# Optimization experiments

Hardware: AMD Instinct MI355X
Metric: run time of the kernel (lower is better)

The kernel has to match this reference:

```python
"""Two-layer interleaved hybrid decoder trunk (causal).

Layer 0: macaron half-step SwiGLU -> Griffin recurrent block (RG-LRU) -> macaron half-step SwiGLU.
Layer 1: macaron half-step SwiGLU -> LongNet-style mixture of dilated sliding-window attentions
         (QK-norm, shared T5 relative-position bias, groups merged by softmax denominators) -> half-step SwiGLU.
Input  x: (BATCH, SEQ, D_MODEL) float32.  Output: (BATCH, SEQ, D_MODEL).
"""
import math
import jax, jax.numpy as jnp
from jax import lax

D_MODEL = 1024
BATCH = 8
SEQ = 2048
DEPTH = 2

N_MIXERS = 2
N_A_LAYERS = (DEPTH + 1) // 2
N_B_LAYERS = DEPTH // 2
RMS_EPS = 1e-6

D_FF = 2816
FFN_RES = 0.5

D_RNN = 1280
N_RNN_BLOCKS = 10
RNN_BLOCK = D_RNN // N_RNN_BLOCKS
CONV_WIDTH = 4
LRU_C = 8.0

HEAD_DIM = 64
HEADS_PER_GROUP = D_MODEL // HEAD_DIM
DILATION_GROUPS = ((128, 1), (512, 4), (2048, 16))
N_GROUPS = len(DILATION_GROUPS)
N_ATT_HEADS = N_GROUPS * HEADS_PER_GROUP
QKV_WIDTH = 3 * N_ATT_HEADS * HEAD_DIM
ATT_OUT_WIDTH = HEADS_PER_GROUP * HEAD_DIM
N_BUCKETS = 32
MAX_DISTANCE = 2048


def rms_norm(x, g):
    xf = x.astype(jnp.float32)
    y = xf * lax.rsqrt(jnp.mean(xf * xf, axis=-1, keepdims=True) + RMS_EPS)
    return (y * g.astype(jnp.float32)).astype(x.dtype)


def swiglu(x, w_in, w_out):
    gate, up = jnp.split(x @ w_in, 2, axis=-1)
    return (jax.nn.silu(gate) * up) @ w_out


def rglru_mixer(x, w_in, conv_w, conv_b, w_a, b_a, w_x, b_x, lam, w_out):
    B, S, _ = x.shape
    gate, u = jnp.split(x @ w_in, 2, axis=-1)
    up = jnp.pad(u, ((0, 0), (CONV_WIDTH - 1, 0), (0, 0)))
    conv = conv_b
    for k in range(CONV_WIDTH):
        conv = conv + up[:, k:k + S] * conv_w[k]
    uf = conv.astype(jnp.float32)
    ub = uf.reshape(B, S, N_RNN_BLOCKS, RNN_BLOCK)
    r = jax.nn.sigmoid(jnp.einsum('bsnc,ncd->bsnd', ub, w_a.astype(jnp.float32)).reshape(B, S, D_RNN) + b_a.astype(jnp.float32))
    i = jax.nn.sigmoid(jnp.einsum('bsnc,ncd->bsnd', ub, w_x.astype(jnp.float32)).reshape(B, S, D_RNN) + b_x.astype(jnp.float32))
    log_a = -LRU_C * r * jax.nn.softplus(-lam.astype(jnp.float32))
    a = jnp.exp(log_a)
    b = jnp.sqrt(-jnp.expm1(2.0 * log_a)) * (i * uf)

    def combine(left, right):
        a1, b1 = left
        a2, b2 = right
        return a1 * a2, a2 * b1 + b2

    _, h = lax.associative_scan(combine, (a, b), axis=1)
    y = h.astype(x.dtype) * jax.nn.gelu(gate)
    return y @ w_out


def t5_causal_bucket(dist):
    max_exact = N_BUCKETS // 2
    n = jnp.maximum(dist, 0)
    nf = jnp.maximum(n, 1).astype(jnp.float32)
    large = max_exact + (jnp.log(nf / max_exact) / math.log(MAX_DISTANCE / max_exact) * (N_BUCKETS - max_exact)).astype(jnp.int32)
    large = jnp.minimum(large, N_BUCKETS - 1)
    return jnp.where(n < max_exact, n, large)


def dilated_group(q, k, v, bias_tbl, window, dilation):
    B, S, H, Dh = q.shape
    d = dilation
    blk = window // dilation
    span = d * blk
    Sp = ((S + span - 1) // span) * span
    pad = ((0, 0), (0, Sp - S), (0, 0), (0, 0))
    L = Sp // d
    nb = L // blk

    def to_sub(t):
        t = jnp.pad(t, pad).reshape(B, L, d, H, Dh).transpose(0, 2, 1, 3, 4)
        return t.reshape(B, d, nb, blk, H, Dh)

    def with_prev(t):
        prev = jnp.pad(t, ((0, 0), (0, 0), (1, 0), (0, 0), (0, 0), (0, 0)))[:, :, :-1]
        return jnp.concatenate([prev, t], axis=3)

    qs = to_sub(q).astype(jnp.float32)
    ks = with_prev(to_sub(k)).astype(jnp.float32)
    vs = with_prev(to_sub(v))
    scores = jnp.einsum('brnqhc,brnkhc->brnhqk', qs, ks) * (HEAD_DIM ** -0.5)

    qi = jnp.arange(blk)[:, None]
    kj = jnp.arange(2 * blk)[None, :]
    dist = qi - kj + blk
    band = (dist >= 0) & (dist <= blk)
    key_exists = (jnp.arange(nb)[:, None, None] > 0) | (kj[None] >= blk)
    mask = (band[None] & key_exists)[:, None]
    bias = bias_tbl.astype(jnp.float32)[t5_causal_bucket(dist * d)].transpose(2, 0, 1)
    scores = jnp.where(mask, scores + bias, -jnp.inf)
    lse = jax.nn.logsumexp(scores, axis=-1)
    p = jnp.exp(scores - lse[..., None])
    o = jnp.einsum('brnhqk,brnkhc->brnqhc', p, vs.astype(jnp.float32))
    o = o.reshape(B, d, L, H, Dh).transpose(0, 2, 1, 3, 4).reshape(B, Sp, H, Dh)[:, :S]
    lse = lse.transpose(0, 1, 2, 4, 3).reshape(B, d, L, H).transpose(0, 2, 1, 3).reshape(B, Sp, H)[:, :S]
    return o, lse


def dilated_attention(x, w_qkv, q_gain, k_gain, rel_bias, w_o):
    B, S, _ = x.shape
    qkv = (x @ w_qkv).reshape(B, S, 3, N_GROUPS, HEADS_PER_GROUP, HEAD_DIM)
    q = rms_norm(qkv[:, :, 0], q_gain)
    k = rms_norm(qkv[:, :, 1], k_gain)
    v = qkv[:, :, 2]
    outs, lses = [], []
    for g, (window, dilation) in enumerate(DILATION_GROUPS):
        tbl = rel_bias[:, g * HEADS_PER_GROUP:(g + 1) * HEADS_PER_GROUP]
        o, lse = dilated_group(q[:, :, g], k[:, :, g], v[:, :, g], tbl, window, dilation)
        outs.append(o)
        lses.append(lse)
    wts = jax.nn.softmax(jnp.stack(lses, axis=0), axis=0)
    o = jnp.einsum('gbsh,gbshc->bshc', wts, jnp.stack(outs, axis=0))
    return o.reshape(B, S, ATT_OUT_WIDTH).astype(x.dtype) @ w_o


def setup_inputs(seed: int = 0) -> dict:
    key = jax.random.key(seed)
    ks = jax.random.split(key, 24)
    nrm = jax.random.normal
    f32 = jnp.float32
    x = nrm(ks[0], (BATCH, SEQ, D_MODEL), f32)
    norm_g = 1.0 + 0.05 * nrm(ks[1], (DEPTH, 3, D_MODEL), f32)
    ffn_w_in = nrm(ks[2], (DEPTH, 2, D_MODEL, 2 * D_FF), f32) * D_MODEL ** -0.5
    ffn_w_out = nrm(ks[3], (DEPTH, 2, D_FF, D_MODEL), f32) * D_FF ** -0.5
    rnn_w_in = nrm(ks[4], (N_A_LAYERS, D_MODEL, 2 * D_RNN), f32) * D_MODEL ** -0.5
    rnn_conv_w = nrm(ks[5], (N_A_LAYERS, CONV_WIDTH, D_RNN), f32) * CONV_WIDTH ** -0.5
    rnn_conv_b = 0.02 * nrm(ks[6], (N_A_LAYERS, D_RNN), f32)
    rnn_w_a = nrm(ks[7], (N_A_LAYERS, N_RNN_BLOCKS, RNN_BLOCK, RNN_BLOCK), f32) * RNN_BLOCK ** -0.5
    rnn_b_a = 0.02 * nrm(ks[8], (N_A_LAYERS, D_RNN), f32)
    rnn_w_x = nrm(ks[9], (N_A_LAYERS, N_RNN_BLOCKS, RNN_BLOCK, RNN_BLOCK), f32) * RNN_BLOCK ** -0.5
    rnn_b_x = 0.02 * nrm(ks[10], (N_A_LAYERS, D_RNN), f32)
    a_c = jax.random.uniform(ks[11], (N_A_LAYERS, D_RNN), f32, 0.9, 0.999)
    a_base = a_c ** (1.0 / LRU_C)
    rnn_lambda = jnp.log(a_base) - jnp.log1p(-a_base)
    rnn_w_out = nrm(ks[12], (N_A_LAYERS, D_RNN, D_MODEL), f32) * D_RNN ** -0.5
    att_w_qkv = nrm(ks[13], (N_B_LAYERS, D_MODEL, QKV_WIDTH), f32) * D_MODEL ** -0.5
    att_q_gain = 1.0 + 0.05 * nrm(ks[14], (N_B_LAYERS, HEAD_DIM), f32)
    att_k_gain = 1.0 + 0.05 * nrm(ks[15], (N_B_LAYERS, HEAD_DIM), f32)
    att_w_o = nrm(ks[16], (N_B_LAYERS, ATT_OUT_WIDTH, D_MODEL), f32) * ATT_OUT_WIDTH ** -0.5
    rel_bias = 0.5 * nrm(ks[17], (N_BUCKETS, N_ATT_HEADS), f32)
    return {'x': x, 'norm_g': norm_g, 'ffn_w_in': ffn_w_in, 'ffn_w_out': ffn_w_out,
            'rnn_w_in': rnn_w_in, 'rnn_conv_w': rnn_conv_w, 'rnn_conv_b': rnn_conv_b,
            'rnn_w_a': rnn_w_a, 'rnn_b_a': rnn_b_a, 'rnn_w_x': rnn_w_x, 'rnn_b_x': rnn_b_x,
            'rnn_lambda': rnn_lambda, 'rnn_w_out': rnn_w_out,
            'att_w_qkv': att_w_qkv, 'att_q_gain': att_q_gain, 'att_k_gain': att_k_gain,
            'att_w_o': att_w_o, 'rel_bias': rel_bias}


def reference(x, norm_g, ffn_w_in, ffn_w_out, rnn_w_in, rnn_conv_w, rnn_conv_b,
              rnn_w_a, rnn_b_a, rnn_w_x, rnn_b_x, rnn_lambda, rnn_w_out,
              att_w_qkv, att_q_gain, att_k_gain, att_w_o, rel_bias):
    for layer in range(DEPTH):
        g = norm_g[layer]
        x = x + FFN_RES * swiglu(rms_norm(x, g[0]), ffn_w_in[layer, 0], ffn_w_out[layer, 0])
        h = rms_norm(x, g[1])
        j = layer // N_MIXERS
        if layer % N_MIXERS == 0:
            x = x + rglru_mixer(h, rnn_w_in[j], rnn_conv_w[j], rnn_conv_b[j], rnn_w_a[j], rnn_b_a[j],
                                rnn_w_x[j], rnn_b_x[j], rnn_lambda[j], rnn_w_out[j])
        else:
            x = x + dilated_attention(h, att_w_qkv[j], att_q_gain[j], att_k_gain[j], rel_bias, att_w_o[j])
        x = x + FFN_RES * swiglu(rms_norm(x, g[2]), ffn_w_in[layer, 1], ffn_w_out[layer, 1])
    return x
```

## Files before the change

### kernel.hip

```cpp
#include <hip/hip_runtime.h>
#include <cstdio>
#include <cstdint>

#ifndef SINGLE_LAUNCH
#define SINGLE_LAUNCH 1
#define DUP_MASK 0u
#define DUP_N 1
#define DUP_EXTRA_BARRIERS 0
#define DUP_SKIP_EPI 0
#endif

namespace pg8 {
#define PG8_LAS __attribute__((address_space(3)))
typedef unsigned short bf16_t;
typedef short bf16x8 __attribute__((ext_vector_type(8)));
typedef float f32x4 __attribute__((ext_vector_type(4)));
typedef unsigned u32x4 __attribute__((ext_vector_type(4)));
constexpr int BM = 256, BK = 64, HALF = 128, HTB = HALF * BK * 2, STAGE_BYTES = 8 * HTB, NXCD = 8, WGM = 8;

__host__ __device__ __forceinline__ int lds_byte(int r, int c) { const int st = (r >> 4) * 2 + (c >> 5), rr = r & 15, cc = c & 31, ob = rr * 64 + cc * 2; return st * 1024 + (ob ^ (((ob >> 9) & 1) << 5)); }
__host__ __device__ __forceinline__ void stage_rc(int b, int& R, int& C) { const int st = b / 1024, sb = b % 1024, swz = sb ^ (((sb >> 9) & 1) << 5); R = (st >> 1) * 16 + swz / 64; C = (st & 1) * 32 + (swz % 64) / 2; }
__host__ __device__ __forceinline__ int perm32(int rho) { const int n = rho >> 4, i = rho & 15; return 8 * (i >> 2) + 4 * n + (i & 3); }

struct Unit { int pm, pn; };
struct Gemm { const bf16_t* A; const bf16_t* Bt; int M, N, K; };

struct StaticOrder {
    int nM, nN, nwg, G, c;
    __host__ __device__ void init(int M, int N, int G_, int c_) { nM = M / BM; nN = N / BM; nwg = nM * nN; G = G_; c = c_; }
    __host__ __device__ bool next(int i, Unit& u) const {
        const long L = (long)i * G + c; if (L >= nwg) return false;
        int wgid = (int)L; { const int q = nwg / NXCD, r = nwg % NXCD, xcd = wgid % NXCD, off = wgid / NXCD; wgid = (xcd < r ? xcd * (q + 1) : r * (q + 1) + (xcd - r) * q) + off; }
        const int nig = WGM * nN, gid = wgid / nig, fm = gid * WGM, gsz = (nM - fm) < WGM ? (nM - fm) : WGM;
        u.pm = fm + ((wgid % nig) % gsz); u.pn = (wgid % nig) / gsz; return true;
    }
    __device__ __forceinline__ void a_ready(const Unit&) const {}
    __device__ __forceinline__ void done(const Unit&) const {}
};

__device__ __forceinline__ unsigned cvt_pk_bf16(float lo, float hi) { unsigned r; asm volatile("v_cvt_pk_bf16_f32 %0, %1, %2" : "=v"(r) : "v"(lo), "v"(hi)); return r; }

template <class Epi, class Sched, bool ALIGN_EPI = false, bool SP2 = false>
__device__ __forceinline__ void gemm_phase(PG8_LAS unsigned char* lds, const Gemm g, const Sched& S, const Epi& E) {
    int tid_ = threadIdx.x; asm volatile("" : "+v"(tid_));
    const int tid = tid_, wid = __builtin_amdgcn_readfirstlane(tid >> 6), lane = tid & 63, wr = wid >> 2, wc = wid & 3, fr = lane & 15, fq = lane >> 4;
    const int K = g.K, nt = K / BK;
    unsigned voffA[2], voffB[2];
#pragma unroll
    for (int i = 0; i < 2; ++i) { int R, C; stage_rc(tid * 16 + i * 8192, R, C); const int Rb = Epi::PERM ? ((R & ~31) + perm32(R & 31)) : R;
        voffA[i] = (unsigned)(R * K + C) * 2u; voffB[i] = (unsigned)(Rb * K + C) * 2u; }
    const size_t kstep = (size_t)(BK * 2);
    const size_t hstep = (size_t)HALF * K * 2;
    const size_t tstep = 2 * hstep;
    const unsigned ldsw = (unsigned)wid * 1024u;
    const int aoff = lds_byte(wr * 64 + fr, fq * 8), boff = lds_byte(wc * 32 + fr, fq * 8);
#define PG8_SA(b, h) (((b) * 2 + (h)) * HTB)
#define PG8_SB(b, h) ((4 + (b) * 2 + (h)) * HTB)
#define PG8_STAGE(bufoff, gbase, voff) do { _Pragma("unroll") for (int _i = 0; _i < 2; ++_i) \
        __builtin_amdgcn_global_load_lds((const unsigned*)((const char*)(gbase) + (voff)[_i]), (PG8_LAS unsigned*)(lds + (bufoff) + ldsw + _i * 8192), 16, 0, 0); } while (0)
#define PG8_LDA(dst, b, h) do { _Pragma("unroll") for (int m = 0; m < 4; ++m) _Pragma("unroll") for (int k = 0; k < 2; ++k) dst[m][k] = *(const PG8_LAS bf16x8*)(lds + PG8_SA(b, h) + aoff + m * 2048 + k * 1024); } while (0)
#define PG8_LDB(dst, b, h) do { _Pragma("unroll") for (int n = 0; n < 2; ++n) _Pragma("unroll") for (int k = 0; k < 2; ++k) dst[n][k] = *(const PG8_LAS bf16x8*)(lds + PG8_SB(b, h) + boff + n * 2048 + k * 1024); } while (0)
#define PG8_MMA(ai, bj, At, Bt) do { __builtin_amdgcn_s_setprio(1); _Pragma("unroll") for (int m = 0; m < 4; ++m) _Pragma("unroll") for (int n = 0; n < 2; ++n) _Pragma("unroll") for (int k = 0; k < 2; ++k) \
        acc[ai][bj][m][n] = __builtin_amdgcn_mfma_f32_16x16x32_bf16(Bt[n][k], At[m][k], acc[ai][bj][m][n], 0, 0, 0); __builtin_amdgcn_s_setprio(0); } while (0)
#define PG8_WAIT_V(n) asm volatile("s_waitcnt vmcnt(" #n ")" ::: "memory")
#define PG8_WAIT_L(n) asm volatile("s_waitcnt lgkmcnt(" #n ")" ::: "memory")
#define PG8_BAR __builtin_amdgcn_s_barrier()
#define PG8_SCHED __builtin_amdgcn_sched_barrier(0)
    Unit cur, nxt; int ui = 0;
    if (!S.next(0, cur)) return;
    f32x4 acc[2][2][4][2];
#pragma unroll
    for (int a = 0; a < 2; ++a)
#pragma unroll
        for (int b = 0; b < 2; ++b)
#pragma unroll
            for (int m = 0; m < 4; ++m)
#pragma unroll
                for (int n = 0; n < 2; ++n) acc[a][b][m][n] = (f32x4){0.f, 0.f, 0.f, 0.f};
    bf16x8 At[4][2], B0[2][2], B1[2][2];
    const char* cA = (const char*)g.A + (size_t)cur.pm * tstep; const char* cB = (const char*)g.Bt + (size_t)cur.pn * tstep;
    S.a_ready(cur);
    if constexpr (SP2) {
        PG8_STAGE(PG8_SB(0, 0), cB, voffB); PG8_STAGE(PG8_SB(0, 1), cB + hstep, voffB); PG8_STAGE(PG8_SA(0, 0), cA, voffA); PG8_STAGE(PG8_SA(0, 1), cA + hstep, voffA);
        if (wr == 1) PG8_BAR;
        PG8_WAIT_V(2); PG8_BAR;
        PG8_STAGE(PG8_SB(1, 0), cB + kstep, voffB); PG8_STAGE(PG8_SA(1, 0), cA + kstep, voffA); PG8_STAGE(PG8_SB(1, 1), cB + hstep + kstep, voffB);
        PG8_WAIT_V(6); PG8_BAR;
    } else {
        PG8_STAGE(PG8_SB(0, 0), cB, voffB); PG8_STAGE(PG8_SA(0, 0), cA, voffA); PG8_STAGE(PG8_SB(0, 1), cB + hstep, voffB); PG8_STAGE(PG8_SA(0, 1), cA + hstep, voffA);
        if (wr == 1) PG8_BAR;
        PG8_WAIT_V(4); PG8_BAR;
        PG8_STAGE(PG8_SB(1, 0), cB + kstep, voffB); PG8_STAGE(PG8_SA(1, 0), cA + kstep, voffA); PG8_STAGE(PG8_SB(1, 1), cB + hstep + kstep, voffB);
        PG8_WAIT_V(6); PG8_BAR;
    }
    for (;;) {
        const bool has_next = S.next(ui + 1, nxt);
        const char* nA = has_next ? (const char*)g.A + (size_t)nxt.pm * tstep : cA; const char* nB = has_next ? (const char*)g.Bt + (size_t)nxt.pn * tstep : cB;
        for (int t = 0; t < nt; t += 2) {
            const bool last = (t == nt - 2);
            const char* a1 = cA + (size_t)(t + 1) * kstep;
            const char* a2 = last ? nA : cA + (size_t)(t + 2) * kstep; const char* b2 = last ? nB : cB + (size_t)(t + 2) * kstep;
            const char* a3 = a2 + kstep; const char* b3 = b2 + kstep;
            if (last && has_next) S.a_ready(nxt);
            if constexpr (SP2) {
            PG8_LDB(B0, 0, 0); PG8_LDB(B1, 0, 1); PG8_SCHED; PG8_LDA(At, 0, 0); PG8_STAGE(PG8_SA(1, 1), a1 + hstep, voffA);
            PG8_WAIT_V(8); PG8_WAIT_L(0); PG8_BAR; PG8_MMA(0, 0, At, B0); PG8_MMA(0, 1, At, B1); PG8_BAR; PG8_SCHED;
            PG8_LDA(At, 0, 1); PG8_STAGE(PG8_SB(0, 0), b2, voffB); PG8_STAGE(PG8_SB(0, 1), b2 + hstep, voffB); PG8_STAGE(PG8_SA(0, 0), a2, voffA);
            PG8_WAIT_V(8); PG8_WAIT_L(0); PG8_BAR; PG8_MMA(1, 0, At, B0); PG8_MMA(1, 1, At, B1); PG8_BAR; PG8_SCHED;
            PG8_LDB(B0, 1, 0); PG8_LDB(B1, 1, 1); PG8_SCHED; PG8_LDA(At, 1, 0); PG8_STAGE(PG8_SA(0, 1), a2 + hstep, voffA);
            PG8_WAIT_V(8); PG8_WAIT_L(0); PG8_BAR; PG8_MMA(0, 0, At, B0); PG8_MMA(0, 1, At, B1); PG8_BAR; PG8_SCHED;
            PG8_LDA(At, 1, 1); PG8_STAGE(PG8_SB(1, 0), b3, voffB); PG8_STAGE(PG8_SB(1, 1), b3 + hstep, voffB); PG8_STAGE(PG8_SA(1, 0), a3, voffA);
            PG8_WAIT_V(8); PG8_WAIT_L(0); PG8_BAR; PG8_MMA(1, 0, At, B0); PG8_MMA(1, 1, At, B1); PG8_BAR; PG8_SCHED;
            } else {
            PG8_LDB(B0, 0, 0); PG8_SCHED; PG8_LDA(At, 0, 0); PG8_STAGE(PG8_SA(1, 1), a1 + hstep, voffA);
            PG8_WAIT_L(8); PG8_BAR; PG8_WAIT_L(0); PG8_MMA(0, 0, At, B0); PG8_BAR; PG8_SCHED;
            PG8_LDB(B1, 0, 1); PG8_STAGE(PG8_SB(0, 0), b2, voffB);
            PG8_BAR; PG8_WAIT_L(0); PG8_MMA(0, 1, At, B1); PG8_BAR;
            PG8_LDA(At, 0, 1); PG8_STAGE(PG8_SA(0, 0), a2, voffA);
            PG8_BAR; PG8_WAIT_L(0); PG8_MMA(1, 0, At, B0); PG8_BAR; PG8_SCHED;
            PG8_STAGE(PG8_SB(0, 1), b2 + hstep, voffB);
            PG8_WAIT_V(6); PG8_BAR; PG8_MMA(1, 1, At, B1); PG8_BAR;
            PG8_LDB(B0, 1, 0); PG8_SCHED; PG8_LDA(At, 1, 0); PG8_STAGE(PG8_SA(0, 1), a2 + hstep, voffA);
            PG8_WAIT_L(8); PG8_BAR; PG8_WAIT_L(0); PG8_MMA(0, 0, At, B0); PG8_BAR; PG8_SCHED;
            PG8_LDB(B1, 1, 1); PG8_STAGE(PG8_SB(1, 0), b3, voffB);
            PG8_BAR; PG8_WAIT_L(0); PG8_MMA(0, 1, At, B1); PG8_BAR;
            PG8_LDA(At, 1, 1); PG8_STAGE(PG8_SA(1, 0), a3, voffA);
            PG8_BAR; PG8_WAIT_L(0); PG8_MMA(1, 0, At, B0); PG8_BAR; PG8_SCHED;
            PG8_STAGE(PG8_SB(1, 1), b3 + hstep, voffB);
            PG8_WAIT_V(6); PG8_BAR; PG8_MMA(1, 1, At, B1); PG8_BAR;
            }
        }
        if constexpr (ALIGN_EPI) { if (wr == 0) PG8_BAR; }
        E(acc, cur, ui, wr, wc, fr, fq); S.done(cur);
        if (!has_next) break;
#pragma unroll
        for (int a = 0; a < 2; ++a)
#pragma unroll
            for (int b = 0; b < 2; ++b)
#pragma unroll
                for (int m = 0; m < 4; ++m)
#pragma unroll
                    for (int n = 0; n < 2; ++n) acc[a][b][m][n] = (f32x4){0.f, 0.f, 0.f, 0.f};
        cur = nxt; cA = nA; cB = nB; ++ui;
        if constexpr (ALIGN_EPI) { if (wr == 1) PG8_BAR; }
    }
    PG8_WAIT_V(0);
    if constexpr (!ALIGN_EPI) { if (wr == 0) PG8_BAR; }
    PG8_BAR;
#undef PG8_SA
#undef PG8_SB
#undef PG8_STAGE
#undef PG8_LDA
#undef PG8_LDB
#undef PG8_MMA
#undef PG8_WAIT_V
#undef PG8_WAIT_L
#undef PG8_BAR
#undef PG8_SCHED
}
}

constexpr int BATCH = 8, SEQ = 2048, D = 1024, M = BATCH * SEQ;
constexpr int FF = 2816, DRNN = 1280, NBLK = 10, RBLK = 128, CONVW = 4;
constexpr int NHEAD = 16, HD = 64, NGRP = 3, NQKV = 9216;
constexpr float RMS_EPS = 1e-6f;
constexpr float LOG2E = 1.4426950408889634f;
constexpr int NWAVES = 8;

typedef unsigned short bf16;
typedef unsigned v4u __attribute__((ext_vector_type(4)));
typedef unsigned v2u __attribute__((ext_vector_type(2)));
typedef float f32x4 __attribute__((ext_vector_type(4)));
#define GAS __attribute__((address_space(1)))
#define LAS __attribute__((address_space(3)))
typedef GAS unsigned gu32;
#define RLX_AGENT __ATOMIC_RELAXED, __HIP_MEMORY_SCOPE_AGENT
#define LDS_WAIT() asm volatile("s_waitcnt lgkmcnt(0)" ::: "memory")

constexpr size_t MiB = 1u << 20;
constexpr size_t WS_CTL = 0, CTL_ZERO_BYTES = 1 * MiB;
constexpr size_t WS_SSQ = 1 * MiB;
constexpr size_t WS_BIAS = 2 * MiB;
constexpr size_t WS_XB = 3 * MiB;
constexpr size_t WS_WO = 35 * MiB;
constexpr size_t WS_WQKV = 37 * MiB;
constexpr size_t WS_QKV = 55 * MiB;
constexpr size_t QKV_SLAB = (size_t)M * 1024 * 2;
constexpr size_t WS_LSE = 343 * MiB;
constexpr size_t WS_END = 346 * MiB;
constexpr size_t WS_WIN0 = 55 * MiB, WS_WOUT0 = 66 * MiB, WS_WIN1 = 72 * MiB, WS_WOUT1 = 83 * MiB, WS_WIN2 = 89 * MiB, WS_WOUT2 = 100 * MiB;
constexpr size_t WS_WRIN = 106 * MiB, WS_WROUT = 111 * MiB, WS_WA = 114 * MiB, WS_WX = 114 * MiB + 512 * 1024;
constexpr size_t WS_ACT = 115 * MiB;
constexpr size_t WS_G = 203 * MiB, WS_U = 243 * MiB, WS_Y = 283 * MiB;
constexpr size_t WS_ATT = WS_QKV + 3 * QKV_SLAB;
constexpr size_t WS_WIN3 = WS_QKV + 6 * QKV_SLAB, WS_WOUT3 = WS_WIN3 + 11 * MiB;
constexpr size_t WS_ACT3 = WS_QKV;
static_assert(WS_Y + (size_t)M * DRNN * 2 <= WS_LSE && WS_ACT + (size_t)M * FF * 2 <= WS_G && WS_WX + 327680 <= WS_ACT, "ws map");
static_assert(WS_QKV + 9 * QKV_SLAB == WS_LSE && WS_LSE + (size_t)3 * M * 16 * 4 <= WS_END, "ws map");
constexpr int CW_BAR = 4096;

constexpr int RING_BYTES = 131072, LDSCTL_OFF = RING_BYTES, MISC_OFF = LDSCTL_OFF + 320;
constexpr int RSTD_OFF = RING_BYTES + 1024, RSTD_MAX_UNITS = 9, GAIN_OFF = RSTD_OFF + RSTD_MAX_UNITS * 256 * 4;
constexpr int LDS_BYTES = 147456;
static_assert(GAIN_OFF + 512 <= LDS_BYTES, "LDS map");

#define XB_TMO      128
#define XB_XCNT(j)  (256  + 64 * (j))
#define XB_XSUB(j)  (1280 + 64 * (j))
#define XB_XGEN(j)  (2304 + 64 * (j))
#define XB_TOP      3328
#define XB_TOPGEN   3392
#define XCD_BAR_WORDS 3456
#define XB_SPIN_CAP (1u << 18)
__device__ __forceinline__ unsigned xb_ld(unsigned* p)              { return __hip_atomic_load(p, __ATOMIC_RELAXED, __HIP_MEMORY_SCOPE_AGENT); }
// ... 201 lines not shown
#pragma unroll
                for (int bj = 0; bj < 2; ++bj) {
                    const f32x4 a0 = v[bj][0] * gv[bj][0] * rn, a1 = v[bj][1] * gv[bj][1] * rn;
                    v4u w; w.x = pg8::cvt_pk_bf16(a0[0], a0[1]); w.y = pg8::cvt_pk_bf16(a0[2], a0[3]); w.z = pg8::cvt_pk_bf16(a1[0], a1[1]); w.w = pg8::cvt_pk_bf16(a1[2], a1[3]);
                    *(v4u*)(dst + 32 * bj) = w;
                }
            }
    }
};

struct Args { const float* in[18]; float* out; unsigned char* ws; int ph_lo, ph_hi; };
enum { I_X = 0, I_NORMG, I_FFN_WIN, I_FFN_WOUT, I_RNN_WIN, I_CONV_W, I_CONV_B, I_WA, I_BA, I_WX, I_BX, I_LAM, I_RNN_WOUT, I_WQKV, I_QGAIN, I_KGAIN, I_WO, I_RELB };

struct Ctx { LAS unsigned char* lds; int tid, lane, wave, G, vcu; unsigned char* ws; };

typedef short v4i16_t __attribute__((ext_vector_type(4)));
__device__ __forceinline__ v4i16_t vtr16(const LAS unsigned char* p) { return __builtin_amdgcn_ds_read_tr16_b64_v4i16((LAS v4i16_t*)p); }
enum { CM_NONE = 0, CM_FFN = 1, CM_QKV = 2 };
__device__ __forceinline__ int colmap(int mode, int vr) {
    if (mode == CM_FFN) { const int pn = vr >> 8, w = vr & 255; return (w >> 7) * FF + 128 * pn + (w & 127); }
    if (mode == CM_QKV) { const int pn = vr >> 8, w = vr & 255, bj = w >> 7, wc = (w >> 5) & 3, j = w & 31; return 256 * pn + 64 * wc + 32 * bj + j; }
    return vr;
}
__device__ __forceinline__ void transpose_item(const float* W, int K, int N, const float* gvec, bf16* WT, int mode, LAS unsigned char* scr, int item, int lane) {
    const int nblk = N / 64, kb = item / nblk, nb = item - kb * nblk, k0 = 64 * kb, vr0 = 64 * nb;
    const int col4 = lane & 15, rsub = lane >> 4, nsrc = colmap(mode, vr0 + 32 * (col4 >> 3)) + (col4 & 7) * 4;
    const float* src = W + (size_t)(k0 + rsub) * N + nsrc;
    f32x4 w[16];
#pragma unroll
    for (int i = 0; i < 16; ++i) w[i] = *(const GAS f32x4*)(src + (size_t)(4 * i) * N);
    if (gvec) {
#pragma unroll
        for (int i = 0; i < 16; ++i) w[i] = w[i] * gvec[k0 + 4 * i + rsub];
    }
#pragma unroll
    for (int i = 0; i < 16; ++i) { v2u p; p.x = pg8::cvt_pk_bf16(w[i][0], w[i][1]); p.y = pg8::cvt_pk_bf16(w[i][2], w[i][3]);
        *(LAS v2u*)(scr + (col4 >> 3) * 4096 + (4 * i + rsub) * 64 + (col4 & 7) * 8) = p; }
    const int q = (lane & 15) >> 2, p4 = lane & 3, gidx = lane >> 4;
#pragma unroll
    for (int r = 0; r < 8; ++r) { const int nb16 = r >> 1, kh = r & 1, kbase = 32 * kh + 8 * gidx;
        const LAS unsigned char* a = scr + (nb16 >> 1) * 4096 + (kbase + q) * 64 + ((nb16 & 1) * 16 + 4 * p4) * 2;
        const v4i16_t lo = vtr16(a), hi = vtr16(a + 4 * 64);
        v4u o; { const v2u l2 = __builtin_bit_cast(v2u, lo), h2 = __builtin_bit_cast(v2u, hi); o.x = l2.x; o.y = l2.y; o.z = h2.x; o.w = h2.y; }
        *(GAS v4u*)(WT + (size_t)(vr0 + nb16 * 16 + (lane & 15)) * K + k0 + kbase) = o; }
}
struct MatJob { const float* W; int K, N; const float* g; bf16* WT; int mode; };
__device__ __forceinline__ MatJob mat_job(const Ctx& C, const Args& a, int idx) {
    unsigned char* ws = C.ws; const float* ng = a.in[I_NORMG]; MatJob j;
    switch (idx) {
    case 0: j = MatJob{a.in[I_FFN_WIN] + (size_t)0 * D * 2 * FF, D, 2 * FF, ng + 0 * D, (bf16*)(ws + WS_WIN0), CM_FFN}; break;
    case 1: j = MatJob{a.in[I_FFN_WOUT] + (size_t)0 * FF * D, FF, D, nullptr, (bf16*)(ws + WS_WOUT0), CM_NONE}; break;
    case 2: j = MatJob{a.in[I_RNN_WIN], D, 2 * DRNN, ng + 1 * D, (bf16*)(ws + WS_WRIN), CM_NONE}; break;
    case 3: j = MatJob{a.in[I_RNN_WOUT], DRNN, D, nullptr, (bf16*)(ws + WS_WROUT), CM_NONE}; break;
    case 4: j = MatJob{a.in[I_FFN_WIN] + (size_t)1 * D * 2 * FF, D, 2 * FF, ng + 2 * D, (bf16*)(ws + WS_WIN1), CM_FFN}; break;
    case 5: j = MatJob{a.in[I_FFN_WOUT] + (size_t)1 * FF * D, FF, D, nullptr, (bf16*)(ws + WS_WOUT1), CM_NONE}; break;
    case 6: j = MatJob{a.in[I_FFN_WIN] + (size_t)2 * D * 2 * FF, D, 2 * FF, ng + 3 * D, (bf16*)(ws + WS_WIN2), CM_FFN}; break;
    case 7: j = MatJob{a.in[I_FFN_WOUT] + (size_t)2 * FF * D, FF, D, nullptr, (bf16*)(ws + WS_WOUT2), CM_NONE}; break;
    case 8: j = MatJob{a.in[I_WQKV], D, NQKV, ng + 4 * D, (bf16*)(ws + WS_WQKV), CM_QKV}; break;
    case 9: j = MatJob{a.in[I_WO], D, D, nullptr, (bf16*)(ws + WS_WO), CM_NONE}; break;
    case 10: j = MatJob{a.in[I_FFN_WIN] + (size_t)3 * D * 2 * FF, D, 2 * FF, ng + 5 * D, (bf16*)(ws + WS_WIN3), CM_FFN}; break;
    default: j = MatJob{a.in[I_FFN_WOUT] + (size_t)3 * FF * D, FF, D, nullptr, (bf16*)(ws + WS_WOUT3), CM_NONE}; break;
    }
    return j;
}
__device__ __forceinline__ void convert_mats(const Ctx& C, const Args& a, int first, int last, int gw, int NGW) {
    LAS unsigned char* scr = C.lds + C.wave * 8192;
    int base = 0;
    for (int mi = first; mi < last; ++mi) {
        const MatJob j = mat_job(C, a, mi); const int cnt = (j.K / 64) * (j.N / 64);
        int it = (gw - base) % NGW; if (it < 0) it += NGW;
        for (; it < cnt; it += NGW) transpose_item(j.W, j.K, j.N, j.g, j.WT, j.mode, scr, it, C.lane);
        base += cnt;
    }
}
__device__ __forceinline__ int t5_bucket(int n) {
    if (n < 16) return n;
    int b = 16;
    b += (n >= 22) + (n >= 30) + (n >= 40) + (n >= 54) + (n >= 73) + (n >= 99) + (n >= 134) + (n >= 182) + (n >= 246) + (n >= 332) + (n >= 450) + (n >= 609) + (n >= 825) + (n >= 1117) + (n >= 1513);
    return b;
}
__device__ __forceinline__ void p_prologue(const Ctx& C, const Args& a) {
    const int gw = C.vcu * NWAVES + C.wave, NGW = C.G * NWAVES;
    convert_mats(C, a, 0, 3, gw, NGW);
    {   LAS unsigned char* scr = C.lds + C.wave * 8192;
        for (int it = gw; it < 2 * NBLK * 4; it += NGW) { const int which = it / (NBLK * 4), r = it % (NBLK * 4), blk = r >> 2, sub = r & 3;
            const float* W = (which ? a.in[I_WX] : a.in[I_WA]) + (size_t)blk * RBLK * RBLK; bf16* WT = (bf16*)(C.ws + (which ? WS_WX : WS_WA)) + (size_t)blk * RBLK * RBLK;
            transpose_item(W, RBLK, RBLK, nullptr, WT, CM_NONE, scr, sub, C.lane); } }
    const float* x = a.in[I_X]; bf16* xb = (bf16*)(C.ws + WS_XB); float* ssq = (float*)(C.ws + WS_SSQ);
    for (int m = gw; m < M; m += NGW) {
        const GAS f32x4* xr = (const GAS f32x4*)(x + (size_t)m * D) + C.lane; f32x4 v[4]; float s = 0.f;
#pragma unroll
        for (int j = 0; j < 4; ++j) { v[j] = xr[64 * j]; s += (v[j].x * v[j].x + v[j].y * v[j].y) + (v[j].z * v[j].z + v[j].w * v[j].w); }
        s = wave_sum(s);
        GAS v2u* o8 = (GAS v2u*)(xb + (size_t)m * D) + C.lane;
#pragma unroll
        for (int j = 0; j < 4; ++j) { v2u w; w.x = pk2(v[j].x, v[j].y); w.y = pk2(v[j].z, v[j].w); o8[64 * j] = w; }
        if (C.lane < 16) ssq[(size_t)m * 16 + C.lane] = (C.lane == 0) ? s : 0.f;
    }
    float* bt = (float*)(C.ws + WS_BIAS); const float* rb = a.in[I_RELB];
    for (int i = blockIdx.x * 512 + C.tid; i < 48 * 129; i += C.G * 512) { const int gh = i / 129, dist = i - gh * 129, g = gh >> 4;
        bt[gh * 132 + dist] = rb[t5_bucket(dist << (2 * g)) * 48 + gh] * LOG2E; }
}

typedef float f32x16 __attribute__((ext_vector_type(16)));
typedef short bf16x8v __attribute__((ext_vector_type(8)));
constexpr int RM_WB = 0, RM_WB_GATE = 64 * 272, RM_CW = 36864, RM_CMP = RM_CW + 2560, RM_TILE = 49152, RM_TILE_BYTES = 36 * 256, RM_END = RM_TILE + 8 * RM_TILE_BYTES;
static_assert(RM_WB + 2 * RM_WB_GATE <= RM_CW && RM_CMP + 2 * 2 * 8 * 64 * 4 <= RM_TILE && RM_END <= RING_BYTES, "rnn-mid LDS map");
__device__ __forceinline__ bf16x8v pack8(const float (&v)[8]) {
    v4u w; w.x = pg8::cvt_pk_bf16(v[0], v[1]); w.y = pg8::cvt_pk_bf16(v[2], v[3]); w.z = pg8::cvt_pk_bf16(v[4], v[5]); w.w = pg8::cvt_pk_bf16(v[6], v[7]);
    return __builtin_bit_cast(bf16x8v, w);
}
__device__ __forceinline__ void p_rnn_mid(const Ctx& C, const Args& a) {
    const bf16* U = (const bf16*)(C.ws + WS_U); const bf16* Gb = (const bf16*)(C.ws + WS_G); bf16* Y = (bf16*)(C.ws + WS_Y);
    const bf16* WAb = (const bf16*)(C.ws + WS_WA); const bf16* WXb = (const bf16*)(C.ws + WS_WX);
    LAS unsigned char* L = C.lds;
    LAS float* CW = (LAS float*)(L + RM_CW); LAS float* CMP = (LAS float*)(L + RM_CMP);
    const int wave = C.wave;
    LAS unsigned char* wt = L + RM_TILE + wave * RM_TILE_BYTES;
    for (int item = blockIdx.x; item < BATCH * NBLK * 2; item += C.G) {
        const int b = item / (NBLK * 2), n = (item % (NBLK * 2)) >> 1, half = item & 1;
        int tid = C.tid; asm volatile("" : "+v"(tid));
        const int lane = tid & 63, r32 = lane & 31, hh = lane >> 5;
        __syncthreads();
#pragma unroll
        for (int p = 0; p < 4; ++p) { const int idx = p * 512 + tid, gate = idx >> 10, rem = idx & 1023, row = rem >> 4, c16 = rem & 15;
            const v4u w = *(const v4u*)((gate ? WXb : WAb) + (size_t)(n * 128 + 64 * half + row) * 128 + c16 * 8);
            *(LAS v4u*)(L + RM_WB + gate * RM_WB_GATE + row * 272 + c16 * 16) = w; }
        CW[tid] = a.in[I_CONV_W][(tid >> 7) * DRNN + n * 128 + (tid & 127)];
        if (tid < 128) CW[512 + tid] = a.in[I_CONV_B][n * 128 + tid];
        __syncthreads();
        float ba[2], bx[2], spl[2], Ht[2];
#pragma unroll
        for (int cb = 0; cb < 2; ++cb) { const int ch = n * 128 + 64 * half + 32 * cb + r32; ba[cb] = a.in[I_BA][ch]; bx[cb] = a.in[I_BX][ch];
            spl[cb] = -8.0f * LOG2E * log1pf(expf(-a.in[I_LAM][ch])); Ht[cb] = 0.f; }
        bf16x8v idf[2];
#pragma unroll
        for (int sp = 0; sp < 2; ++sp)
#pragma unroll
            for (int j = 0; j < 8; ++j) idf[sp][j] = (16 * sp + 8 * hh + j == r32) ? (short)0x3F80 : (short)0;
        const int urow = lane >> 4, uch = lane & 15, grow = lane >> 3, gch = lane & 7;
        v4u uraw[9], graw[4];
#define RM_LOADU(TILE) do { const int tp_ = (TILE) * 256 + wave * 32; const int ub_ = (b * SEQ + tp_ - 3 + urow) * DRNN + n * 128 + uch * 8;        \
        _Pragma("unroll") for (int i_ = 0; i_ < 9; ++i_) uraw[i_] = *(const v4u*)(U + (ptrdiff_t)(ub_ + i_ * 4 * DRNN)); \
        if (tp_ == 0 && urow < 3) uraw[0] = (v4u){0u, 0u, 0u, 0u};         } while (0)
#define RM_LOADG(TILE) do { const int gb_ = (b * SEQ + (TILE) * 256 + wave * 32 + grow) * DRNN + n * 128 + 64 * half + gch * 8; \
        _Pragma("unroll") for (int i_ = 0; i_ < 4; ++i_) graw[i_] = *(const v4u*)(Gb + (unsigned)(gb_ + i_ * 8 * DRNN)); } while (0)
        for (int tile = 0; tile < 8; ++tile) {
            const int tposw = tile * 256 + wave * 32;
            const size_t tok0 = (size_t)b * SEQ + tposw;
            LAS float* CWt = CW; LAS unsigned char* WBt = L + RM_WB; asm volatile("" : "+v"(CWt), "+v"(WBt));
            RM_LOADU(tile); RM_LOADG(tile);
#pragma unroll
            for (int i = 0; i < 9; ++i) { const int rl = 4 * i + urow; *(LAS v4u*)(wt + rl * 256 + ((uch ^ (rl & 15)) << 4)) = uraw[i]; }
            bf16x8v af[8];
#pragma unroll
            for (int s = 0; s < 8; ++s) {
                const int c0 = 16 * s + 8 * hh;
                float v[8];
                { const f32x4 b0 = *(const LAS f32x4*)(CWt + 512 + c0), b1 = *(const LAS f32x4*)(CWt + 512 + c0 + 4);
                  v[0] = b0[0]; v[1] = b0[1]; v[2] = b0[2]; v[3] = b0[3]; v[4] = b1[0]; v[5] = b1[1]; v[6] = b1[2]; v[7] = b1[3]; }
#pragma unroll
                for (int k = 0; k < 4; ++k) { const f32x4 w0 = *(const LAS f32x4*)(CWt + k * 128 + c0), w1 = *(const LAS f32x4*)(CWt + k * 128 + c0 + 4);
                    const v4u uu = *(const LAS v4u*)(wt + (r32 + k) * 256 + (((2 * s + hh) ^ ((r32 + k) & 15)) << 4));
                    v[0] += w0[0] * bf_lo(uu.x); v[1] += w0[1] * bf_hi(uu.x); v[2] += w0[2] * bf_lo(uu.y); v[3] += w0[3] * bf_hi(uu.y);
                    v[4] += w1[0] * bf_lo(uu.z); v[5] += w1[1] * bf_hi(uu.z); v[6] += w1[2] * bf_lo(uu.w); v[7] += w1[3] * bf_hi(uu.w); }
                af[s] = pack8(v);
                __builtin_amdgcn_sched_barrier(0);
            }
#pragma unroll
            for (int i = 0; i < 4; ++i) *(LAS v4u*)(wt + (8 * i + grow) * 128 + gch * 16) = graw[i];
            f32x16 acc[2][2], ufa[2];
#pragma unroll
            for (int cb = 0; cb < 2; ++cb)
#pragma unroll
                for (int e = 0; e < 16; ++e) { acc[0][cb][e] = 0.f; acc[1][cb][e] = 0.f; ufa[cb][e] = 0.f; }
#pragma unroll
            for (int s = 0; s < 8; ++s)
#pragma unroll
                for (int gt = 0; gt < 2; ++gt)
#pragma unroll
                    for (int cb = 0; cb < 2; ++cb) {
                        const bf16x8v bfr = *(const LAS bf16x8v*)(WBt + gt * RM_WB_GATE + (32 * cb + r32) * 272 + (16 * s + 8 * hh) * 2);
                        acc[gt][cb] = __builtin_amdgcn_mfma_f32_32x32x16_bf16(af[s], bfr, acc[gt][cb], 0, 0, 0);
                        if (gt == 1 && cb == 1 && (s & 1)) __builtin_amdgcn_sched_barrier(0);
                    }
#pragma unroll
            for (int cb = 0; cb < 2; ++cb)
#pragma unroll
                for (int sp = 0; sp < 2; ++sp) { const bf16x8v asel = half ? af[4 + 2 * cb + sp] : af[2 * cb + sp];
                    ufa[cb] = __builtin_amdgcn_mfma_f32_32x32x16_bf16(asel, idf[sp], ufa[cb], 0, 0, 0); }
#pragma unroll
            for (int cb = 0; cb < 2; ++cb)
#pragma unroll
                for (int e = 0; e < 16; ++e) {
                    const float uf = ufa[cb][e];
                    const float r = fast_sigmoid(acc[0][cb][e] + ba[cb]), ii = fast_sigmoid(acc[1][cb][e] + bx[cb]);
                    const float av = __builtin_amdgcn_exp2f(r * spl[cb]);
                    const float bv = __builtin_amdgcn_sqrtf(fmaxf(1.f - av * av, 0.f)) * (ii * uf);
                    acc[0][cb][e] = av; acc[1][cb][e] = bv;
                }
            float A0[2][4], B0[2][4], A1[2][4], B1[2][4];
            const int par = tile & 1;
#pragma unroll
            for (int cb = 0; cb < 2; ++cb) {
                float Aw = 1.f, Bw = 0.f;
#pragma unroll
                for (int q = 0; q < 4; ++q) {
                    const float a0 = acc[0][cb][4 * q], a1 = acc[0][cb][4 * q + 1], a2 = acc[0][cb][4 * q + 2], a3 = acc[0][cb][4 * q + 3];
                    const float Ag = (a0 * a1) * (a2 * a3);
                    const float Bg = ((acc[1][cb][4 * q] * a1 + acc[1][cb][4 * q + 1]) * a2 + acc[1][cb][4 * q + 2]) * a3 + acc[1][cb][4 * q + 3];
                    const float pA = __shfl_xor(Ag, 32), pB = __shfl_xor(Bg, 32);
                    A0[cb][q] = hh ? pA : Ag; B0[cb][q] = hh ? pB : Bg; A1[cb][q] = hh ? Ag : pA; B1[cb][q] = hh ? Bg : pB;
                    Bw = Bw * A0[cb][q] + B0[cb][q]; Aw *= A0[cb][q]; Bw = Bw * A1[cb][q] + B1[cb][q]; Aw *= A1[cb][q];
                }
                if (hh == 0) { CMP[((par * 2 + 0) * 8 + wave) * 64 + 32 * cb + r32] = Aw; CMP[((par * 2 + 1) * 8 + wave) * 64 + 32 * cb + r32] = Bw; }
            }
            __syncthreads();
#pragma unroll
            for (int cb = 0; cb < 2; ++cb) {
                float h = Ht[cb], hin = 0.f;
#pragma unroll
                for (int v = 0; v < 8; ++v) { const float Av = CMP[((par * 2 + 0) * 8 + v) * 64 + 32 * cb + r32], Bv = CMP[((par * 2 + 1) * 8 + v) * 64 + 32 * cb + r32];
                    hin = (v == wave) ? h : hin; h = Av * h + Bv; }
                Ht[cb] = h;
                float hc = hin;
#pragma unroll
                for (int q = 0; q < 4; ++q) {
                    const float c0 = hc; hc = A0[cb][q] * hc + B0[cb][q]; const float c1 = hc; hc = A1[cb][q] * hc + B1[cb][q];
                    float hv = hh ? c1 : c0;
#pragma unroll
                    for (int i = 0; i < 4; ++i) { const int e = 4 * q + i; hv = acc[0][cb][e] * hv + acc[1][cb][e];
                        const int tl = (e & 3) + 8 * (e >> 2) + 4 * hh;
                        LAS bf16* gp = (LAS bf16*)(wt + tl * 128 + (32 * cb + r32) * 2);
                        *gp = (bf16)f2bf(hv * bf2f(*gp)); }
                }
            }
#pragma unroll
            for (int i = 0; i < 4; ++i) { const v4u w = *(const LAS v4u*)(wt + (8 * i + grow) * 128 + gch * 16);
                *(v4u*)(Y + (unsigned)(((int)tok0 + 8 * i + grow) * DRNN + n * 128 + 64 * half + gch * 8)) = w; }
        }
#undef RM_LOADU
#undef RM_LOADG
    }
    const int nitems = BATCH * NBLK * 2;
    if (C.G > nitems) { if ((int)blockIdx.x >= nitems) convert_mats(C, a, 3, 10, ((int)blockIdx.x - nitems) * NWAVES + wave, (C.G - nitems) * NWAVES); }
    else { __syncthreads(); convert_mats(C, a, 3, 10, (int)blockIdx.x * NWAVES + wave, C.G * NWAVES); }
}
constexpr int AT_EXT = 0, AT_VT = 48 * 192 * 4;
struct AttnUnit { bf16* qbase; const bf16* kres; const bf16* vres; int l0, kb_lo, eoff, g, bh, llin0; };
__device__ __forceinline__ AttnUnit attn_unit(bf16* QKV, int it, int wave) {
    AttnUnit u; const size_t SLAB = (size_t)M * 1024;
    const int g = it >> 10, rem = it & 1023, bh = rem >> 3, chunk = (rem + (it >> 8)) & 7, l2d = 2 * g, L = SEQ >> l2d;
    u.g = g; u.bh = bh; u.llin0 = chunk * 256 + wave * 32; u.l0 = u.llin0 & (L - 1); u.kb_lo = (u.l0 - 128) > 0 ? (u.l0 - 128) : 0; u.eoff = (g * 16 + (bh & 15)) * 192;
    u.qbase = QKV + (size_t)g * SLAB + ((size_t)bh * SEQ + u.llin0) * HD;
    u.kres = u.qbase + 3 * SLAB - (size_t)u.l0 * HD; u.vres = u.qbase + 6 * SLAB - (size_t)u.l0 * HD;
    return u;
}
__device__ __forceinline__ void p_attn(const Ctx& C, const bool dry) {
    bf16* QKV = (bf16*)(C.ws + WS_QKV); float* LSE = (float*)(C.ws + WS_LSE); const float* bt = (const float*)(C.ws + WS_BIAS);
    LAS float* ext = (LAS float*)(C.lds + AT_EXT);
    LAS unsigned char* vt = C.lds + AT_VT + C.wave * 8192; LAS unsigned char* kt = vt + 4096;
    const int lane = C.lane, r32 = lane & 31, hh = lane >> 5, wave = C.wave, tid = C.tid;
    const int crow8 = lane >> 3, cch = lane & 7;
    const int vtr_off = (4 * hh + ((lane & 15) >> 2)) * 64 + ((lane >> 4) & 1) * 32 + (lane & 3) * 8;
    for (int i = tid; i < 48 * 192; i += 512) { const int gh = i / 192, dist = i - gh * 192 - 32; ext[i] = (dist >= 0 && dist <= 128) ? bt[gh * 132 + dist] : -1e30f; }
    __syncthreads();
    const int total = NGRP * BATCH * NHEAD * 8;
    int it = blockIdx.x;
    if (it >= total) return;
    AttnUnit cu = attn_unit(QKV, it, wave), nu = cu;
    v4u qfn[4], kfn[4], vvn[4];
#define AT_LOADKV(U, KB) do { const bf16* kblk_ = (U).kres + (size_t)(KB) * HD; const bf16* vblk_ = (U).vres + (size_t)(KB) * HD; \
        _Pragma("unroll") for (int i_ = 0; i_ < 4; ++i_) { vvn[i_] = *(const v4u*)(vblk_ + (8 * i_ + crow8) * HD + cch * 8); kfn[i_] = *(const v4u*)(kblk_ + (8 * i_ + crow8) * HD + cch * 8); } } while (0)
#define AT_LOADQ(U) do { _Pragma("unroll") for (int i_ = 0; i_ < 4; ++i_) qfn[i_] = *(const v4u*)((U).qbase + (8 * i_ + crow8) * HD + cch * 8); } while (0)
#define AT_TILE2FRAG(RAW, FR) do { _Pragma("unroll") for (int i_ = 0; i_ < 4; ++i_) *(LAS v4u*)(kt + (8 * i_ + crow8) * 128 + ((cch ^ crow8) << 4)) = RAW[i_]; \
        _Pragma("unroll") for (int s_ = 0; s_ < 4; ++s_) FR[s_] = *(const LAS bf16x8v*)(kt + r32 * 128 + (((2 * s_ + hh) ^ (r32 & 7)) << 4)); } while (0)
    AT_LOADQ(cu); AT_LOADKV(cu, cu.l0);
    for (;;) {
        bf16x8v qf[4];
        AT_TILE2FRAG(qfn, qf);
        f32x16 o0, o1;
#pragma unroll
        for (int e = 0; e < 16; ++e) { o0[e] = 0.f; o1[e] = 0.f; }
        float mrow = -1e30f, lsum = 0.f;
        const bool has_next = (it + C.G) < total;
        for (int kb = cu.l0; kb >= cu.kb_lo; kb -= 32) {
            v4u vv[4], kraw[4]; bf16x8v kf[4];
#pragma unroll
            for (int i = 0; i < 4; ++i) { vv[i] = vvn[i]; kraw[i] = kfn[i]; }
            if (kb - 32 >= cu.kb_lo) { AT_LOADKV(cu, kb - 32); }
            else if (has_next) { nu = attn_unit(QKV, it + C.G, wave); AT_LOADQ(nu); AT_LOADKV(nu, nu.l0); }
#pragma unroll
            for (int i = 0; i < 4; ++i) *(LAS v4u*)(vt + (cch >> 2) * 2048 + (8 * i + crow8) * 64 + (cch & 3) * 16) = vv[i];
            AT_TILE2FRAG(kraw, kf);
            f32x16 p;
#pragma unroll
            for (int e = 0; e < 16; ++e) p[e] = 0.f;
#pragma unroll
            for (int s = 0; s < 4; ++s) p = __builtin_amdgcn_mfma_f32_32x32x16_bf16(kf[s], qf[s], p, 0, 0, 0);
            const int eb = cu.eoff + cu.l0 + r32 - kb - 4 * hh + 32;
            float bm = -1e30f;
#pragma unroll
            for (int e = 0; e < 16; ++e) { p[e] += ext[eb - ((e & 3) + 8 * (e >> 2))]; bm = fmaxf(bm, p[e]); }
            bm = fmaxf(bm, __shfl_xor(bm, 32));
            const float mn = fmaxf(mrow, bm), alpha = __builtin_amdgcn_exp2f(mrow - mn); mrow = mn;
            float ps = 0.f;
#pragma unroll
            for (int e = 0; e < 16; ++e) { p[e] = __builtin_amdgcn_exp2f(p[e] - mn); ps += p[e]; }
            lsum = lsum * alpha + ps;
#pragma unroll
            for (int e = 0; e < 16; ++e) { o0[e] *= alpha; o1[e] *= alpha; }
            bf16x8v pf[2];
#pragma unroll
            for (int s = 0; s < 2; ++s) { const float t8[8] = {p[8 * s], p[8 * s + 1], p[8 * s + 2], p[8 * s + 3], p[8 * s + 4], p[8 * s + 5], p[8 * s + 6], p[8 * s + 7]}; pf[s] = pack8(t8); }
#pragma unroll
            for (int s = 0; s < 2; ++s) {
                const v4i16_t a00 = vtr16(vt + 0 * 2048 + (16 * s) * 64 + vtr_off), a01 = vtr16(vt + 0 * 2048 + (16 * s + 8) * 64 + vtr_off);
                const v4i16_t a10 = vtr16(vt + 1 * 2048 + (16 * s) * 64 + vtr_off), a11 = vtr16(vt + 1 * 2048 + (16 * s + 8) * 64 + vtr_off);
                const bf16x8v va0 = (bf16x8v){a00[0], a00[1], a00[2], a00[3], a01[0], a01[1], a01[2], a01[3]};
                const bf16x8v va1 = (bf16x8v){a10[0], a10[1], a10[2], a10[3], a11[0], a11[1], a11[2], a11[3]};
                o0 = __builtin_amdgcn_mfma_f32_32x32x16_bf16(va0, pf[s], o0, 0, 0, 0);
                o1 = __builtin_amdgcn_mfma_f32_32x32x16_bf16(va1, pf[s], o1, 0, 0, 0);
            }
        }
        const float ltot = lsum + __shfl_xor(lsum, 32), inv = 1.f / ltot;
#pragma unroll
        for (int q = 0; q < 4; ++q) {
            v2u w0, w1;
            w0.x = pg8::cvt_pk_bf16(o0[4 * q] * inv, o0[4 * q + 1] * inv); w0.y = pg8::cvt_pk_bf16(o0[4 * q + 2] * inv, o0[4 * q + 3] * inv);
            w1.x = pg8::cvt_pk_bf16(o1[4 * q] * inv, o1[4 * q + 1] * inv); w1.y = pg8::cvt_pk_bf16(o1[4 * q + 2] * inv, o1[4 * q + 3] * inv);
            *(LAS v2u*)(kt + r32 * 128 + ((q ^ (r32 & 7)) << 4) + 8 * hh) = w0; *(LAS v2u*)(kt + r32 * 128 + (((4 + q) ^ (r32 & 7)) << 4) + 8 * hh) = w1;
        }
        if (!dry)
#pragma unroll
        for (int i = 0; i < 4; ++i) { const v4u w = *(const LAS v4u*)(kt + (8 * i + crow8) * 128 + ((cch ^ crow8) << 4)); *(v4u*)(cu.qbase + (8 * i + crow8) * HD + cch * 8) = w; }
        if (hh == 0) { const int l2d = 2 * cu.g, L = SEQ >> l2d, llin = cu.llin0 + r32, rres = llin >> (11 - l2d), l = llin & (L - 1), t = (l << l2d) + rres, row = (cu.bh >> 4) * SEQ + t;
            LSE[((size_t)cu.g * M + row) * 16 + (cu.bh & 15)] = mrow + log2f(ltot); }
        if (!has_next) break;
// ... 122 lines not shown
```

Measured before the change: 1.764 ms.

## Restructure GEMM LDS swizzle, RG-LRU conv as sliding window, double-buffer B loads

Changes the GEMM LDS layout to an 8-row XOR swizzle, with matching fragment address computation, to reduce bank conflicts. In the RG-LRU kernel, each lane now computes the causal depthwise conv for 8 consecutive tokens from 11 loaded rows, so U loads are reused across taps. Results are written back to LDS as bf16 and reread as MFMA A-fragments. Weight-fragment loads for the gate MFMAs are now double-buffered in registers. This adds register pressure and an extra LDS round trip.

```diff
diff --git a/kernel.hip b/kernel.hip
--- a/kernel.hip
+++ b/kernel.hip
@@ -18,8 +18,8 @@
 typedef unsigned u32x4 __attribute__((ext_vector_type(4)));
 constexpr int BM = 256, BK = 64, HALF = 128, HTB = HALF * BK * 2, STAGE_BYTES = 8 * HTB, NXCD = 8, WGM = 8;
 
-__host__ __device__ __forceinline__ int lds_byte(int r, int c) { const int st = (r >> 4) * 2 + (c >> 5), rr = r & 15, cc = c & 31, ob = rr * 64 + cc * 2; return st * 1024 + (ob ^ (((ob >> 9) & 1) << 5)); }
-__host__ __device__ __forceinline__ void stage_rc(int b, int& R, int& C) { const int st = b / 1024, sb = b % 1024, swz = sb ^ (((sb >> 9) & 1) << 5); R = (st >> 1) * 16 + swz / 64; C = (st & 1) * 32 + (swz % 64) / 2; }
+__host__ __device__ __forceinline__ int lds_byte(int r, int c) { return (r >> 3) * 1024 + (r & 7) * 128 + ((((c >> 3) ^ (r & 7)) & 7) << 4) + (c & 7) * 2; }
+__host__ __device__ __forceinline__ void stage_rc(int b, int& R, int& C) { const int sidx = b / 1024, w = b % 1024, rowin = w / 128, pch = (w % 128) / 16; R = sidx * 8 + rowin; C = ((pch ^ rowin) & 7) * 8; }
 __host__ __device__ __forceinline__ int perm32(int rho) { const int n = rho >> 4, i = rho & 15; return 8 * (i >> 2) + 4 * n + (i & 3); }
 
 struct Unit { int pm, pn; };
@@ -58,8 +58,8 @@
 #define PG8_SB(b, h) ((4 + (b) * 2 + (h)) * HTB)
 #define PG8_STAGE(bufoff, gbase, voff) do { _Pragma("unroll") for (int _i = 0; _i < 2; ++_i) \
         __builtin_amdgcn_global_load_lds((const unsigned*)((const char*)(gbase) + (voff)[_i]), (PG8_LAS unsigned*)(lds + (bufoff) + ldsw + _i * 8192), 16, 0, 0); } while (0)
-#define PG8_LDA(dst, b, h) do { _Pragma("unroll") for (int m = 0; m < 4; ++m) _Pragma("unroll") for (int k = 0; k < 2; ++k) dst[m][k] = *(const PG8_LAS bf16x8*)(lds + PG8_SA(b, h) + aoff + m * 2048 + k * 1024); } while (0)
-#define PG8_LDB(dst, b, h) do { _Pragma("unroll") for (int n = 0; n < 2; ++n) _Pragma("unroll") for (int k = 0; k < 2; ++k) dst[n][k] = *(const PG8_LAS bf16x8*)(lds + PG8_SB(b, h) + boff + n * 2048 + k * 1024); } while (0)
+#define PG8_LDA(dst, b, h) do { _Pragma("unroll") for (int m = 0; m < 4; ++m) _Pragma("unroll") for (int k = 0; k < 2; ++k) dst[m][k] = *(const PG8_LAS bf16x8*)(lds + PG8_SA(b, h) + (aoff ^ (k * 64)) + m * 2048); } while (0)
+#define PG8_LDB(dst, b, h) do { _Pragma("unroll") for (int n = 0; n < 2; ++n) _Pragma("unroll") for (int k = 0; k < 2; ++k) dst[n][k] = *(const PG8_LAS bf16x8*)(lds + PG8_SB(b, h) + (boff ^ (k * 64)) + n * 2048); } while (0)
 #define PG8_MMA(ai, bj, At, Bt) do { __builtin_amdgcn_s_setprio(1); _Pragma("unroll") for (int m = 0; m < 4; ++m) _Pragma("unroll") for (int n = 0; n < 2; ++n) _Pragma("unroll") for (int k = 0; k < 2; ++k) \
         acc[ai][bj][m][n] = __builtin_amdgcn_mfma_f32_16x16x32_bf16(Bt[n][k], At[m][k], acc[ai][bj][m][n], 0, 0, 0); __builtin_amdgcn_s_setprio(0); } while (0)
 #define PG8_WAIT_V(n) asm volatile("s_waitcnt vmcnt(" #n ")" ::: "memory")
@@ -567,21 +567,37 @@
             RM_LOADU(tile); RM_LOADG(tile);
 #pragma unroll
             for (int i = 0; i < 9; ++i) { const int rl = 4 * i + urow; *(LAS v4u*)(wt + rl * 256 + ((uch ^ (rl & 15)) << 4)) = uraw[i]; }
+            {
+                const int tg = lane >> 4, cc = lane & 15;
+                f32x2 wv[4][4], bv2[4];
+#pragma unroll
+                for (int k = 0; k < 4; ++k) { const f32x4 w0 = *(const LAS f32x4*)(CWt + k * 128 + 8 * cc), w1 = *(const LAS f32x4*)(CWt + k * 128 + 8 * cc + 4);
+                    wv[k][0] = (f32x2){w0[0], w0[1]}; wv[k][1] = (f32x2){w0[2], w0[3]}; wv[k][2] = (f32x2){w1[0], w1[1]}; wv[k][3] = (f32x2){w1[2], w1[3]}; }
+                { const f32x4 b0 = *(const LAS f32x4*)(CWt + 512 + 8 * cc), b1 = *(const LAS f32x4*)(CWt + 512 + 8 * cc + 4);
+                  bv2[0] = (f32x2){b0[0], b0[1]}; bv2[1] = (f32x2){b0[2], b0[3]}; bv2[2] = (f32x2){b1[0], b1[1]}; bv2[3] = (f32x2){b1[2], b1[3]}; }
+                v4u ur[11];
+#pragma unroll
+                for (int j = 0; j < 11; ++j) { const int rl = 8 * tg + j; ur[j] = *(const LAS v4u*)(wt + rl * 256 + ((cc ^ (rl & 15)) << 4)); }
+                f32x2 o[8][4];
+#pragma unroll
+                for (int i = 0; i < 8; ++i)
+#pragma unroll
+                    for (int e = 0; e < 4; ++e) o[i][e] = bv2[e];
+#pragma unroll
+                for (int j = 0; j < 11; ++j) {
+                    const f32x2 u0 = (f32x2){bf_lo(ur[j].x), bf_hi(ur[j].x)}, u1 = (f32x2){bf_lo(ur[j].y), bf_hi(ur[j].y)}, u2 = (f32x2){bf_lo(ur[j].z), bf_hi(ur[j].z)}, u3 = (f32x2){bf_lo(ur[j].w), bf_hi(ur[j].w)};
+#pragma unroll
+                    for (int k = 0; k < 4; ++k) { const int i = j - k; if (i >= 0 && i < 8) {
+                        o[i][0] += wv[k][0] * u0; o[i][1] += wv[k][1] * u1; o[i][2] += wv[k][2] * u2; o[i][3] += wv[k][3] * u3; } }
+                }
+#pragma unroll
+                for (int i = 0; i < 8; ++i) { const int rl = 8 * tg + i;
+                    v4u w; w.x = pg8::cvt_pk_bf16(o[i][0].x, o[i][0].y); w.y = pg8::cvt_pk_bf16(o[i][1].x, o[i][1].y); w.z = pg8::cvt_pk_bf16(o[i][2].x, o[i][2].y); w.w = pg8::cvt_pk_bf16(o[i][3].x, o[i][3].y);
+                    *(LAS v4u*)(wt + rl * 256 + ((cc ^ (rl & 15)) << 4)) = w; }
+            }
             bf16x8v af[8];
 #pragma unroll
-            for (int s = 0; s < 8; ++s) {
-                const int c0 = 16 * s + 8 * hh;
-                float v[8];
-                { const f32x4 b0 = *(const LAS f32x4*)(CWt + 512 + c0), b1 = *(const LAS f32x4*)(CWt + 512 + c0 + 4);
-                  v[0] = b0[0]; v[1] = b0[1]; v[2] = b0[2]; v[3] = b0[3]; v[4] = b1[0]; v[5] = b1[1]; v[6] = b1[2]; v[7] = b1[3]; }
-#pragma unroll
-                for (int k = 0; k < 4; ++k) { const f32x4 w0 = *(const LAS f32x4*)(CWt + k * 128 + c0), w1 = *(const LAS f32x4*)(CWt + k * 128 + c0 + 4);
-                    const v4u uu = *(const LAS v4u*)(wt + (r32 + k) * 256 + (((2 * s + hh) ^ ((r32 + k) & 15)) << 4));
-                    v[0] += w0[0] * bf_lo(uu.x); v[1] += w0[1] * bf_hi(uu.x); v[2] += w0[2] * bf_lo(uu.y); v[3] += w0[3] * bf_hi(uu.y);
-                    v[4] += w1[0] * bf_lo(uu.z); v[5] += w1[1] * bf_hi(uu.z); v[6] += w1[2] * bf_lo(uu.w); v[7] += w1[3] * bf_hi(uu.w); }
-                af[s] = pack8(v);
-                __builtin_amdgcn_sched_barrier(0);
-            }
+            for (int s = 0; s < 8; ++s) af[s] = *(const LAS bf16x8v*)(wt + r32 * 256 + (((2 * s + hh) ^ (r32 & 15)) << 4));
 #pragma unroll
             for (int i = 0; i < 4; ++i) *(LAS v4u*)(wt + (8 * i + grow) * 128 + gch * 16) = graw[i];
             f32x16 acc[2][2], ufa[2];
@@ -589,16 +605,19 @@
             for (int cb = 0; cb < 2; ++cb)
 #pragma unroll
                 for (int e = 0; e < 16; ++e) { acc[0][cb][e] = 0.f; acc[1][cb][e] = 0.f; ufa[cb][e] = 0.f; }
-#pragma unroll
-            for (int s = 0; s < 8; ++s)
+            bf16x8v bq[2][4];
+#define RM_LDB(S, DST) do { _Pragma("unroll") for (int g_ = 0; g_ < 2; ++g_) _Pragma("unroll") for (int c_ = 0; c_ < 2; ++c_) \
+                DST[g_ * 2 + c_] = *(const LAS bf16x8v*)(WBt + g_ * RM_WB_GATE + (32 * c_ + r32) * 272 + (16 * (S) + 8 * hh) * 2); } while (0)
+            RM_LDB(0, bq[0]);
+#pragma unroll
+            for (int s = 0; s < 8; ++s) {
+                if (s < 7) RM_LDB(s + 1, bq[(s + 1) & 1]);
 #pragma unroll
                 for (int gt = 0; gt < 2; ++gt)
 #pragma unroll
-                    for (int cb = 0; cb < 2; ++cb) {
-                        const bf16x8v bfr = *(const LAS bf16x8v*)(WBt + gt * RM_WB_GATE + (32 * cb + r32) * 272 + (16 * s + 8 * hh) * 2);
-                        acc[gt][cb] = __builtin_amdgcn_mfma_f32_32x32x16_bf16(af[s], bfr, acc[gt][cb], 0, 0, 0);
-                        if (gt == 1 && cb == 1 && (s & 1)) __builtin_amdgcn_sched_barrier(0);
-                    }
+                    for (int cb = 0; cb < 2; ++cb) acc[gt][cb] = __builtin_amdgcn_mfma_f32_32x32x16_bf16(af[s], bq[s & 1][gt * 2 + cb], acc[gt][cb], 0, 0, 0);
+            }
+#undef RM_LDB
 #pragma unroll
             for (int cb = 0; cb < 2; ++cb)
 #pragma unroll
```

After: 1.727 ms. 1.02x faster.
